# Kernel tuning notes

Measured on AMD Instinct MI355X. Metric: run time of the kernel, lower is better.

## Reference

```python
import jax
import jax.numpy as jnp
from jax import lax

D_MODEL = 2048
BATCH = 1
SEQ = 16384
DEPTH = 2

MLA_HEADS = D_MODEL // 256
MLA_NOPE_DIM = 128
MLA_ROPE_DIM = 64
MLA_V_DIM = 128
Q_LORA = D_MODEL // 4
KV_LORA = D_MODEL // 8
SWA_HEADS = D_MODEL // 256
SWA_KV_HEADS = SWA_HEADS // 4
SWA_HEAD_DIM = 128
WINDOW = 128
Q_BLOCK = 128
ROPE_THETA = 10000.0
MLA_OUT = MLA_HEADS * MLA_V_DIM
SWA_OUT = SWA_HEADS * SWA_HEAD_DIM
D_MIX = MLA_OUT + SWA_OUT
C_Q_END = Q_LORA
C_KV_END = C_Q_END + KV_LORA
K_PE_END = C_KV_END + MLA_ROPE_DIM
Q_S_END = K_PE_END + SWA_HEADS * SWA_HEAD_DIM
K_S_END = Q_S_END + SWA_KV_HEADS * SWA_HEAD_DIM
IN_COLS = K_S_END + SWA_KV_HEADS * SWA_HEAD_DIM
D_FF_DENSE = 5632
N_EXPERTS = 8
TOP_K = 2
D_FF_EXPERT = 7168
MOE_BLOCK = 512
N_DENSE = (DEPTH + 1) // 2
N_MOE = DEPTH // 2
ALPHA = (2 * DEPTH) ** 0.25
BETA = (8 * DEPTH) ** -0.25
LN_EPS = 1e-5
RMS_EPS = 1e-6
NEG_INF = -1e30


def layer_norm(x, g, b):
    xf = x.astype(jnp.float32)
    mu = jnp.mean(xf, axis=-1, keepdims=True)
    var = jnp.mean(jnp.square(xf - mu), axis=-1, keepdims=True)
    y = (xf - mu) * lax.rsqrt(var + LN_EPS) * g.astype(jnp.float32) + b.astype(jnp.float32)
    return y.astype(x.dtype)


def rms_norm(x, g):
    xf = x.astype(jnp.float32)
    y = xf * lax.rsqrt(jnp.mean(jnp.square(xf), axis=-1, keepdims=True) + RMS_EPS) * g.astype(jnp.float32)
    return y.astype(x.dtype)


def rope_tables(seq, dim):
    inv_freq = ROPE_THETA ** (-jnp.arange(0, dim, 2, dtype=jnp.float32) / dim)
    ang = jnp.arange(seq, dtype=jnp.float32)[:, None] * inv_freq[None, :]
    return jnp.cos(ang), jnp.sin(ang)


def apply_rope(t, cos, sin):
    tf = t.astype(jnp.float32)
    t1, t2 = jnp.split(tf, 2, axis=-1)
    c = cos[None, :, None, :]
    s = sin[None, :, None, :]
    return jnp.concatenate([t1 * c - t2 * s, t2 * c + t1 * s], axis=-1).astype(t.dtype)


def mla_attention(q_nope, q_pe, k_nope, k_pe, v):
    B, S, H, _ = q_nope.shape
    nb = S // Q_BLOCK
    scale = (MLA_NOPE_DIM + MLA_ROPE_DIM) ** -0.5
    qn = q_nope.reshape(B, nb, Q_BLOCK, H, MLA_NOPE_DIM).transpose(1, 0, 2, 3, 4)
    qp = q_pe.reshape(B, nb, Q_BLOCK, H, MLA_ROPE_DIM).transpose(1, 0, 2, 3, 4)

    def one_block(args):
        qn_b, qp_b = args
        s = (jnp.einsum('bqhd,bkhd->bhqk', qn_b, k_nope, preferred_element_type=jnp.float32)
             + jnp.einsum('bqhr,bkr->bhqk', qp_b, k_pe, preferred_element_type=jnp.float32)) * scale
        p = jax.nn.softmax(s, axis=-1).astype(v.dtype)
        return jnp.einsum('bhqk,bkhv->bqhv', p, v)

    o = lax.map(one_block, (qn, qp))
    return o.transpose(1, 0, 2, 3, 4).reshape(B, S, H, MLA_V_DIM)


def windowed_sink_gqa(q, k, v, sink):
    B, S, Hq, D = q.shape
    Hkv = k.shape[2]
    G = Hq // Hkv
    nb = S // Q_BLOCK
    qb = q.reshape(B, nb, Q_BLOCK, Hkv, G, D)
    pad = ((0, 0), (Q_BLOCK, Q_BLOCK), (0, 0), (0, 0))
    kp = jnp.pad(k, pad).reshape(B, nb + 2, Q_BLOCK, Hkv, D)
    vp = jnp.pad(v, pad).reshape(B, nb + 2, Q_BLOCK, Hkv, D)
    kb = jnp.concatenate([kp[:, :-2], kp[:, 1:-1], kp[:, 2:]], axis=2)
    vb = jnp.concatenate([vp[:, :-2], vp[:, 1:-1], vp[:, 2:]], axis=2)
    blk = jnp.arange(nb)[:, None] * Q_BLOCK
    qpos = blk + jnp.arange(Q_BLOCK)[None, :]
    kpos = blk - Q_BLOCK + jnp.arange(3 * Q_BLOCK)[None, :]
    mask = ((jnp.abs(qpos[:, :, None] - kpos[:, None, :]) <= WINDOW)
            & (kpos[:, None, :] >= 0) & (kpos[:, None, :] < S))
    s = jnp.einsum('bnqhgd,bnkhd->bnhgqk', qb, kb, preferred_element_type=jnp.float32) * (D ** -0.5)
    s = jnp.where(mask[None, :, None, None, :, :], s, NEG_INF)
    sink_f = sink.astype(jnp.float32).reshape(Hkv, G)[None, None, :, :, None, None]
    m = jnp.maximum(jnp.max(s, axis=-1, keepdims=True), sink_f)
    e = jnp.exp(s - m)
    p = (e / (jnp.sum(e, axis=-1, keepdims=True) + jnp.exp(sink_f - m))).astype(v.dtype)
    o = jnp.einsum('bnhgqk,bnkhd->bnqhgd', p, vb)
    return o.reshape(B, S, Hq, D)


def token_mixer(x, w_in, g_cq, w_qb, g_ckv, w_kvb, sink, g_out_mla, g_out_swa, w_out,
                cos_m, sin_m, cos_s, sin_s):
    B, S, _ = x.shape
    proj = x @ w_in
    c_q, c_kv, k_pe, q_s, k_s, v_s = jnp.split(
        proj, [C_Q_END, C_KV_END, K_PE_END, Q_S_END, K_S_END], axis=-1)
    q = (rms_norm(c_q, g_cq) @ w_qb).reshape(B, S, MLA_HEADS, MLA_NOPE_DIM + MLA_ROPE_DIM)
    q_nope = q[..., :MLA_NOPE_DIM]
    q_pe = apply_rope(q[..., MLA_NOPE_DIM:], cos_m, sin_m)
    kv = (rms_norm(c_kv, g_ckv) @ w_kvb).reshape(B, S, MLA_HEADS, MLA_NOPE_DIM + MLA_V_DIM)
    k_nope = kv[..., :MLA_NOPE_DIM]
    v_m = kv[..., MLA_NOPE_DIM:]
    k_pe = apply_rope(k_pe[:, :, None, :], cos_m, sin_m)[:, :, 0, :]
    o_mla = mla_attention(q_nope, q_pe, k_nope, k_pe, v_m).reshape(B, S, MLA_OUT)
    q_s = apply_rope(q_s.reshape(B, S, SWA_HEADS, SWA_HEAD_DIM), cos_s, sin_s)
    k_s = apply_rope(k_s.reshape(B, S, SWA_KV_HEADS, SWA_HEAD_DIM), cos_s, sin_s)
    v_s = v_s.reshape(B, S, SWA_KV_HEADS, SWA_HEAD_DIM)
    o_swa = windowed_sink_gqa(q_s, k_s, v_s, sink).reshape(B, S, SWA_OUT)
    merged = jnp.concatenate([rms_norm(o_mla, g_out_mla), rms_norm(o_swa, g_out_swa)], axis=-1)
    return merged @ w_out


def swiglu(x, wg, wu, wd):
    return (jax.nn.silu(x @ wg) * (x @ wu)) @ wd


def moe_swiglu(x, w_router, wg, wu, wd):
    B, S, D = x.shape
    N = B * S
    NK = N * TOP_K
    xf = x.reshape(N, D)
    logits = (xf @ w_router).astype(jnp.float32)
    top_l, top_e = lax.top_k(logits, TOP_K)
    gates = jax.nn.softmax(top_l, axis=-1).astype(x.dtype)
    flat_e = top_e.reshape(-1)
    flat_tok = jnp.repeat(jnp.arange(N, dtype=jnp.int32), TOP_K)
    flat_g = gates.reshape(-1)
    order = jnp.argsort(flat_e)
    se, stok, sg = flat_e[order], flat_tok[order], flat_g[order]
    counts = jnp.bincount(flat_e, length=N_EXPERTS)
    offs = jnp.cumsum(counts) - counts
    padded = (counts + MOE_BLOCK - 1) // MOE_BLOCK * MOE_BLOCK
    pad_end = jnp.cumsum(padded)
    pad_offs = pad_end - padded
    dest = pad_offs[se] + jnp.arange(NK, dtype=jnp.int32) - offs[se]
    cap = -(-NK // MOE_BLOCK) * MOE_BLOCK + N_EXPERTS * MOE_BLOCK
    n_blk = cap // MOE_BLOCK
    tok_buf = jnp.zeros((cap,), jnp.int32).at[dest].set(stok)
    gate_buf = jnp.zeros((cap,), x.dtype).at[dest].set(sg)
    blk_e = jnp.minimum(jnp.searchsorted(pad_end, jnp.arange(n_blk) * MOE_BLOCK, side='right'),
                        N_EXPERTS - 1).astype(jnp.int32)
    xs = xf[tok_buf].reshape(n_blk, MOE_BLOCK, D)

    def expert_block(args):
        xb, e = args
        return (jax.nn.silu(xb @ wg[e]) * (xb @ wu[e])) @ wd[e]

    ys = lax.map(expert_block, (xs, blk_e)).reshape(cap, D)
    out = jnp.zeros((N, D), x.dtype).at[tok_buf].add(ys * gate_buf[:, None])
    return out.reshape(B, S, D)


def setup_inputs(seed: int = 0) -> dict:
    key = jax.random.key(seed)
    ks = jax.random.split(key, 24)

    def nrm(k, shape, scale):
        return jax.random.normal(k, shape, jnp.float32) * scale

    def gain(k, shape):
        return 1.0 + 0.02 * jax.random.normal(k, shape, jnp.float32)

    x = jax.random.normal(ks[0], (BATCH, SEQ, D_MODEL), jnp.float32)
    v_cols = SWA_KV_HEADS * SWA_HEAD_DIM
    in_scale = jnp.concatenate([jnp.ones((IN_COLS - v_cols,), jnp.float32),
                                jnp.full((v_cols,), BETA, jnp.float32)])
    w_in = nrm(ks[1], (DEPTH, D_MODEL, IN_COLS), D_MODEL ** -0.5) * in_scale
    g_cq = gain(ks[2], (DEPTH, Q_LORA))
    w_qb = nrm(ks[3], (DEPTH, Q_LORA, MLA_HEADS * (MLA_NOPE_DIM + MLA_ROPE_DIM)), Q_LORA ** -0.5)
    g_ckv = gain(ks[4], (DEPTH, KV_LORA))
    kv_scale = jnp.tile(jnp.concatenate([jnp.ones((MLA_NOPE_DIM,), jnp.float32),
                                         jnp.full((MLA_V_DIM,), BETA, jnp.float32)]), MLA_HEADS)
    w_kvb = nrm(ks[5], (DEPTH, KV_LORA, MLA_HEADS * (MLA_NOPE_DIM + MLA_V_DIM)), KV_LORA ** -0.5) * kv_scale
    sink = nrm(ks[6], (DEPTH, SWA_HEADS), 0.5)
    g_out_mla = gain(ks[7], (DEPTH, MLA_OUT))
    g_out_swa = gain(ks[8], (DEPTH, SWA_OUT))
    w_out = nrm(ks[9], (DEPTH, D_MIX, D_MODEL), D_MIX ** -0.5 * BETA)
    ln1_g = gain(ks[10], (DEPTH, D_MODEL))
    ln1_b = nrm(ks[11], (DEPTH, D_MODEL), 0.02)
    dense_wg = nrm(ks[12], (N_DENSE, D_MODEL, D_FF_DENSE), D_MODEL ** -0.5 * BETA)
    dense_wu = nrm(ks[13], (N_DENSE, D_MODEL, D_FF_DENSE), D_MODEL ** -0.5 * BETA)
    dense_wd = nrm(ks[14], (N_DENSE, D_FF_DENSE, D_MODEL), D_FF_DENSE ** -0.5 * BETA)
    router_w = nrm(ks[15], (N_MOE, D_MODEL, N_EXPERTS), D_MODEL ** -0.5)
    moe_wg = nrm(ks[16], (N_MOE, N_EXPERTS, D_MODEL, D_FF_EXPERT), D_MODEL ** -0.5 * BETA)
    moe_wu = nrm(ks[17], (N_MOE, N_EXPERTS, D_MODEL, D_FF_EXPERT), D_MODEL ** -0.5 * BETA)
    moe_wd = nrm(ks[18], (N_MOE, N_EXPERTS, D_FF_EXPERT, D_MODEL), D_FF_EXPERT ** -0.5 * BETA)
    ln2_g = gain(ks[19], (DEPTH, D_MODEL))
    ln2_b = nrm(ks[20], (DEPTH, D_MODEL), 0.02)
# ... rest of the reference not shown
```

## Files before the change

### kernel.hip

```cpp
#include <hip/hip_runtime.h>
#include <cstdio>
#include <cstdint>

#define LAS __attribute__((address_space(3)))
#define GAS __attribute__((address_space(1)))
typedef unsigned short bf16_t;
typedef short bf16x8 __attribute__((ext_vector_type(8)));
typedef short s16x4 __attribute__((ext_vector_type(4)));
typedef float f32x4 __attribute__((ext_vector_type(4)));
typedef float f32x16 __attribute__((ext_vector_type(16)));
typedef unsigned u32x4 __attribute__((ext_vector_type(4)));
typedef unsigned u32x2 __attribute__((ext_vector_type(2)));

constexpr int S = 16384, D = 2048, DEPTH = 2;
constexpr int IN_COLS = 2368, IN_PAD = 2560, QCOLS = 1536, KVCOLS = 2048, QLORA = 512, KVLORA = 256;
constexpr int FF = 5632, FFE = 7168, NE = 8;
constexpr int MOE_ROWS = 34816;
constexpr float ALPHA = 1.41421356237309515f, LN_EPS = 1e-5f, RMS_EPS = 1e-6f;
constexpr float SCALE_MLA = 0.07216878364870322f, SCALE_SWA = 0.08838834764831845f;

__device__ __forceinline__ unsigned cvt_pk_bf16(float lo, float hi) { unsigned r; asm volatile("v_cvt_pk_bf16_f32 %0, %1, %2" : "=v"(r) : "v"(lo), "v"(hi)); return r; }

__device__ __forceinline__ unsigned pk_fp8x4(float a, float b, float c, float d) { int w = 0; w = __builtin_amdgcn_cvt_pk_fp8_f32(a, b, w, false); w = __builtin_amdgcn_cvt_pk_fp8_f32(c, d, w, true); return (unsigned)w; }
typedef int v6i32 __attribute__((ext_vector_type(6)));
// ... 290 lines not shown
constexpr int RM_BITS = 5;
template <int B = RM_BITS>
__device__ __forceinline__ f32x4 rmant(const f32x4 v) {
    f32x4 r;
#pragma unroll
    for (int i = 0; i < 4; ++i) r[i] = __uint_as_float((__float_as_uint(v[i]) + (1u << (22 - B))) & ~((1u << (23 - B)) - 1u));
    return r;
}

struct EpiInProj {
    static constexpr int MID_T = -1;
    static constexpr bool PERM = true;
    bf16_t *cq, *ckv, *kpe, *qs, *ks, *vs; float *partq, *partkv; const float *cosm, *sinm, *coss, *sins;
    __device__ __forceinline__ void operator()(const f32x4 (&acc)[2][2][4][2], const Unit& u, int wr, int wc, int fr, int fq) const {
        const int row0 = u.pm * BM + wr * 64 + fr;
#pragma unroll
        for (int bj = 0; bj < 2; ++bj) {
            const int tc0 = u.aux * BM + bj * HALF + wc * 32 + fq * 8;
            if (tc0 < 768) {
                bf16_t* base; float* part; int ld, col, ps;
                if (tc0 < 512) { base = cq; ld = 512; col = tc0; part = partq; ps = 16; } else { base = ckv; ld = 256; col = tc0 - 512; part = partkv; ps = 8; }
#pragma unroll
                for (int ai = 0; ai < 2; ++ai)
#pragma unroll
                    for (int m = 0; m < 4; ++m) { const int row = row0 + ai * HALF + m * 16; const f32x4 v0 = acc[ai][bj][m][0], v1 = acc[ai][bj][m][1];
                        *(u32x4*)(base + (size_t)row * ld + col) = pack8(v0, v1);
                        float ss = (v0[0] * v0[0] + v0[1] * v0[1]) + (v0[2] * v0[2] + v0[3] * v0[3]) + (v1[0] * v1[0] + v1[1] * v1[1]) + (v1[2] * v1[2] + v1[3] * v1[3]);
                        ss += __shfl_xor(ss, 16); ss += __shfl_xor(ss, 32);
                        if (fq == 0) part[(size_t)row * ps + (col >> 5)] = ss; }
            } else if (tc0 < 2112) {
                bf16_t* base; const float *ct, *st; int ld, col, half, tw, g;
                if (tc0 < 832) { g = (tc0 - 768) >> 3; base = kpe; ld = 64; col = 4 * g; half = 32; ct = cosm; st = sinm; tw = 32; }
                else if (tc0 < 1856) { const int j = tc0 - 832; g = (j & 127) >> 3; base = qs; ld = 1024; col = (j >> 7) * 128 + 4 * g; half = 64; ct = coss; st = sins; tw = 64; }
                else { const int j = tc0 - 1856; g = (j & 127) >> 3; base = ks; ld = 256; col = (j >> 7) * 128 + 4 * g; half = 64; ct = coss; st = sins; tw = 64; }
#pragma unroll
                for (int ai = 0; ai < 2; ++ai)
#pragma unroll
                    for (int m = 0; m < 4; ++m) { const int row = row0 + ai * HALF + m * 16; const f32x4 x1 = acc[ai][bj][m][0], x2 = acc[ai][bj][m][1];
                        const f32x4 c = *(const f32x4*)(ct + (size_t)row * tw + 4 * g), s = *(const f32x4*)(st + (size_t)row * tw + 4 * g);
                        const f32x4 o1 = x1 * c - x2 * s, o2 = x2 * c + x1 * s;
                        if (tc0 < 832) { unsigned char* kp = (unsigned char*)kpe + (size_t)row * 64 + col;
                            *(unsigned*)kp = pk_fp8x4(o1[0], o1[1], o1[2], o1[3]); *(unsigned*)(kp + 32) = pk_fp8x4(o2[0], o2[1], o2[2], o2[3]); }
                        else { *(u32x2*)(base + (size_t)row * ld + col) = pack4(o1); *(u32x2*)(base + (size_t)row * ld + col + half) = pack4(o2); } }
            } else if (tc0 < 2368) {
                const int col = tc0 - 2112;
#pragma unroll
                for (int ai = 0; ai < 2; ++ai)
#pragma unroll
                    for (int m = 0; m < 4; ++m) { const int row = row0 + ai * HALF + m * 16; *(u32x4*)(vs + (size_t)row * 256 + col) = pack8(acc[ai][bj][m][0], acc[ai][bj][m][1]); }
            }
        }
    }
};
struct EpiQ {
    static constexpr int MID_T = -1;
    static constexpr bool PERM = true;
    bf16_t* q; const float *partq, *cosm, *sinm;
    __device__ __forceinline__ void operator()(const f32x4 (&acc)[2][2][4][2], const Unit& u, int wr, int wc, int fr, int fq) const {
        const int row0 = u.pm * BM + wr * 64 + fr;
        float rs[2][4];
#pragma unroll
        for (int ai = 0; ai < 2; ++ai)
#pragma unroll
            for (int m = 0; m < 4; ++m) { const f32x4* p = (const f32x4*)(partq + (size_t)(row0 + ai * HALF + m * 16) * 16); const f32x4 s = (p[0] + p[1]) + (p[2] + p[3]);
                rs[ai][m] = 1.0f / sqrtf(((s[0] + s[1]) + (s[2] + s[3])) * (1.0f / 512.0f) + RMS_EPS); }
#pragma unroll
        for (int bj = 0; bj < 2; ++bj) {
            const int tc0 = u.aux * BM + bj * HALF + wc * 32 + fq * 8, head = tc0 / 192, j = tc0 - head * 192;
            if (j < 128) {
#pragma unroll
                for (int ai = 0; ai < 2; ++ai)
#pragma unroll
                    for (int m = 0; m < 4; ++m) { const int row = row0 + ai * HALF + m * 16; const f32x4 qa = acc[ai][bj][m][0] * rs[ai][m], qb = acc[ai][bj][m][1] * rs[ai][m];
                        { u32x2 w; w.x = pk_fp8x4(qa[0], qa[1], qa[2], qa[3]); w.y = pk_fp8x4(qb[0], qb[1], qb[2], qb[3]);
                          unsigned char* slot = (unsigned char*)(q + (size_t)row * QCOLS + head * 192); const int jj = j & 63;
                          *(u32x2*)(slot + (j < 64 ? 320 : 128) + jj) = w;
                          const f32x4 da = {__builtin_amdgcn_cvt_f32_fp8((int)w.x, 0), __builtin_amdgcn_cvt_f32_fp8((int)w.x, 1), __builtin_amdgcn_cvt_f32_fp8((int)w.x, 2), __builtin_amdgcn_cvt_f32_fp8((int)w.x, 3)};
                          const f32x4 db = {__builtin_amdgcn_cvt_f32_fp8((int)w.y, 0), __builtin_amdgcn_cvt_f32_fp8((int)w.y, 1), __builtin_amdgcn_cvt_f32_fp8((int)w.y, 2), __builtin_amdgcn_cvt_f32_fp8((int)w.y, 3)};
                          const f32x4 ea = qa + qa - da, eb = qb + qb - db; u32x2 w2; w2.x = pk_fp8x4(ea[0], ea[1], ea[2], ea[3]); w2.y = pk_fp8x4(eb[0], eb[1], eb[2], eb[3]);
                          *(u32x2*)(slot + (j < 64 ? 0 : 64) + jj) = w2; } }
            } else {
                const int g = (j - 128) >> 3, col = head * 192 + 128 + 4 * g;
#pragma unroll
                for (int ai = 0; ai < 2; ++ai)
#pragma unroll
                    for (int m = 0; m < 4; ++m) { const int row = row0 + ai * HALF + m * 16; const f32x4 x1 = acc[ai][bj][m][0] * rs[ai][m], x2 = acc[ai][bj][m][1] * rs[ai][m];
                        const f32x4 c = *(const f32x4*)(cosm + (size_t)row * 32 + 4 * g), s = *(const f32x4*)(sinm + (size_t)row * 32 + 4 * g);
                        const f32x4 r1 = x1 * c - x2 * s, r2 = x2 * c + x1 * s; unsigned char* q8 = (unsigned char*)(q + (size_t)row * QCOLS + head * 192 + 128) + 4 * g;
                        *(unsigned*)q8 = pk_fp8x4(r1[0], r1[1], r1[2], r1[3]); *(unsigned*)(q8 + 32) = pk_fp8x4(r2[0], r2[1], r2[2], r2[3]); }
            }
        }
    }
};
struct EpiKV {
    static constexpr int MID_T = -1;
    static constexpr bool PERM = true;
    bf16_t* kv; const float* partkv; unsigned char* vt; unsigned char* kn8;
    __device__ __forceinline__ void operator()(const f32x4 (&acc)[2][2][4][2], const Unit& u, int wr, int wc, int fr, int fq) const {
        const int row0 = u.pm * BM + wr * 64 + fr;
#pragma unroll
        for (int ai = 0; ai < 2; ++ai)
#pragma unroll
            for (int m = 0; m < 4; ++m) { const int row = row0 + ai * HALF + m * 16; const f32x4* p = (const f32x4*)(partkv + (size_t)row * 8); const f32x4 s = p[0] + p[1];
                const float rs = 1.0f / sqrtf(((s[0] + s[1]) + (s[2] + s[3])) * (1.0f / 256.0f) + RMS_EPS);
                { const f32x4 ka = acc[ai][0][m][0] * rs, kb_ = acc[ai][0][m][1] * rs; const int c = wc * 32 + fq * 8;
                  u32x2 w; w.x = pk_fp8x4(ka[0], ka[1], ka[2], ka[3]); w.y = pk_fp8x4(kb_[0], kb_[1], kb_[2], kb_[3]); *(u32x2*)(kn8 + (size_t)row * 1024 + u.aux * 128 + c) = w; }
                { const f32x4 v0 = acc[ai][1][m][0] * rs, v1 = acc[ai][1][m][1] * rs; const unsigned w0 = pk_fp8x4(v0[0], v0[1], v0[2], v0[3]), w1 = pk_fp8x4(v1[0], v1[1], v1[2], v1[3]);
                  unsigned char* o = vt + ((size_t)(u.aux * 128 + wc * 32 + fq * 8)) * S + row;
#pragma unroll
                  for (int i = 0; i < 4; ++i) { o[(size_t)i * S] = (unsigned char)(w0 >> (8 * i)); o[(size_t)(4 + i) * S] = (unsigned char)(w1 >> (8 * i)); } } }
    }
};
struct EpiResid {
    static constexpr int MID_T = -1;
    static constexpr bool PERM = true;
    const float* xin; float* y; float sc;
    __device__ __forceinline__ void operator()(const f32x4 (&acc)[2][2][4][2], const Unit& u, int wr, int wc, int fr, int fq) const {
        const int row0 = u.pm * BM + wr * 64 + fr;
#pragma unroll
        for (int ai = 0; ai < 2; ++ai)
#pragma unroll
            for (int m = 0; m < 4; ++m) { const size_t ro = (size_t)(row0 + ai * HALF + m * 16) * D;
#pragma unroll
                for (int bj = 0; bj < 2; ++bj) { const size_t o = ro + u.aux * BM + bj * HALF + wc * 32 + fq * 8;
                    const f32x4 a0 = *(const f32x4*)(xin + o), a1 = *(const f32x4*)(xin + o + 4);
                    *(f32x4*)(y + o) = a0 * ALPHA + acc[ai][bj][m][0] * sc; *(f32x4*)(y + o + 4) = a1 * ALPHA + acc[ai][bj][m][1] * sc; }
                asm volatile("" ::: "memory"); }
    }
};
struct EpiResidLN {
    static constexpr int MID_T = -1;
    static constexpr bool PERM = true, PROBE2 = false;
    const float* yin; float* y; float sc; const float* st; const float* g; const float* b;
    __device__ __forceinline__ void operator()(const f32x4 (&acc)[2][2][4][2], const Unit& u, int wr, int wc, int fr, int fq) const {
        const int row0 = u.pm * BM + wr * 64 + fr, col0 = u.aux * BM + wc * 32 + fq * 8;
        f32x4 gg[2][2], bb[2][2];
#pragma unroll
        for (int bj = 0; bj < 2; ++bj)
#pragma unroll
// ... 106 lines not shown
            for (int m = 0; m < 4; ++m)
#pragma unroll
                for (int bj = 0; bj < 2; ++bj) *(u32x4*)(o + (size_t)(row0 + ai * HALF + m * 16) * ld + u.aux * BM + bj * HALF + wc * 32 + fq * 8) = pack8(acc[ai][bj][m][0] * sc, acc[ai][bj][m][1] * sc);
    }
};
struct EpiBf16OutK {
    static constexpr int MID_T = -1;
    static constexpr bool PERM = true;
    bf16_t* o; bf16_t* yp;
    __device__ __forceinline__ void operator()(const f32x4 (&acc)[2][2][4][2], const Unit& u, int wr, int wc, int fr, int fq) const {
        bf16_t* base; int ld;
        if (u.kx) { base = yp + ((size_t)(((u.kx >> 8) & 255) * 128 + (u.kx & 255) - 1) * 256 + wr * 64 + fr) * 256; ld = 256; }
        else { base = o + (size_t)(u.pm * BM + wr * 64 + fr) * D + u.aux * BM; ld = D; }
#pragma unroll
        for (int ai = 0; ai < 2; ++ai)
#pragma unroll
            for (int m = 0; m < 4; ++m)
#pragma unroll
                for (int bj = 0; bj < 2; ++bj) *(u32x4*)(base + (size_t)(ai * HALF + m * 16) * ld + bj * HALF + wc * 32 + fq * 8) = pack8(acc[ai][bj][m][0], acc[ai][bj][m][1]);
    }
};
}

namespace att {
constexpr int NW = 8, QBLK = 32, KVBLK = 64;
constexpr float THR = 8.f;
constexpr int PPITCH = 80;
constexpr int VPITCH = 80;
constexpr float THR8 = 3.f;
constexpr float PK8 = 4.f;
constexpr int SHM_V = KVBLK * 128 * 2, SHM_K = KVBLK * 272, SHM_P = KVBLK * PPITCH;
constexpr int OFF_V = 0, OFF_K = 3 * SHM_V, OFF_P = OFF_K + 2 * SHM_K,     OFF_WS = OFF_P + 2 * SHM_P, OFF_QP = OFF_WS + NW * 64 * 4, SHM_ATTN = OFF_QP + NW * 4096;
typedef LAS const char* lptr;
typedef short v4i16_t __attribute__((ext_vector_type(4)));
#define SBAR() __builtin_amdgcn_sched_barrier(0)
#define PIN(x) asm volatile("" : "+v"(x))
__device__ __forceinline__ int crow(int r, int hi) { return (r & 3) + 8 * (r >> 2) + 4 * hi; }
__device__ __forceinline__ bf16x8 ldk(lptr p) { return *(const LAS bf16x8*)p; }
__device__ __forceinline__ s16x4 vtr(lptr p) { return __builtin_bit_cast(s16x4, __builtin_amdgcn_ds_read_tr16_b64_v4i16((LAS v4i16_t*)p)); }
__device__ __forceinline__ int v_st(int k, int c) { const int kk = (k & ~0xC) | ((k & 4) << 1) | ((k & 8) >> 1); return ((kk >> 3) * 4 + (c >> 5)) * 512 + ((kk & 7) * 32 + (c & 31)) * 2; }
__device__ __forceinline__ int v_rd_base(int lane) { return ((lane & 3) << 3) | (((lane >> 2) & 3) << 6) | (((lane >> 4) & 1) << 5) | (((lane >> 5) & 1) << 8); }
__device__ __forceinline__ bf16x8 pk4(float a0, float a1, float a2, float a3, float a4, float a5, float a6, float a7) {
  const unsigned x0 = cvt_pk_bf16(a0, a1), x1 = cvt_pk_bf16(a2, a3), y0 = cvt_pk_bf16(a4, a5), y1 = cvt_pk_bf16(a6, a7);
  auto r0 = __builtin_amdgcn_permlane32_swap(x0, y0, false, false); auto r1 = __builtin_amdgcn_permlane32_swap(x1, y1, false, false);
  u32x4 w = {r0[0], r1[0], r0[1], r1[1]}; return __builtin_bit_cast(bf16x8, w);
}
constexpr int PD = 2;
constexpr int KP8 = 144;
template <bool R8> __device__ __forceinline__ bf16x8 kfrag(lptr kb, int n) { const int d0 = n >> 1, h = n & 1; return R8 ? ldk(kb + h * (32 * KP8) + d0 * 32) : ldk(kb + h * (32 * 272) + d0 * 32); }
typedef int v8i32_t __attribute__((ext_vector_type(8)));
__device__ __forceinline__ v8i32_t cat8(const bf16x8 a, const bf16x8 b) { return __builtin_bit_cast(v8i32_t, __builtin_shufflevector(__builtin_bit_cast(u32x4, a), __builtin_bit_cast(u32x4, b), 0, 1, 2, 3, 4, 5, 6, 7)); }
template <int NQ, bool DO_QK, bool DO_FIN>
__device__ __forceinline__ void phaseA(f32x16& C0, f32x16& C1, const f32x16& P0, const f32x16& P1, float alphaP, float& l_reg, bf16x8 (&pa)[4],
                                       lptr kb, lptr pb, const bf16x8 (&q0)[2], const bf16x8 (&q1)[2], const bf16x8 (&rq)[2], const bf16x8 (&qr)[8]) {
  constexpr bool R8 = NQ > 8;
  constexpr int NN = R8 ? 0 : 16, NF = R8 ? 6 : 16;
  float s0 = 0.f, s1 = 0.f, s2 = 0.f, s3 = 0.f;
  bf16x8 f[NN + PD]; bf16x8 fa[6][2]; u32x4 pw[2] = {};
  auto afrag = [&](int i, bf16x8 (&d)[2]) { const int blk = i >> 1, h = i & 1; const lptr p = blk < 2 ? kb + h * (32 * KP8) + blk * 64 : pb + h * (32 * PPITCH); d[0] = ldk(p); d[1] = ldk(p + 16); };
  if (DO_QK) {
    if (R8) { afrag(0, fa[0]); afrag(1, fa[1]); }
    else {
#pragma unroll
      for (int n = 0; n < PD; ++n) f[n] = kfrag<false>(kb, n);
    }
  }
#pragma unroll
  for (int n = 0; n < NF; ++n) {
    if (DO_QK) {
      if (R8) {
        if (n + 2 < 6) afrag(n + 2, fa[n + 2]);
        const int blk = n >> 1;
        const v8i32_t b = blk == 0 ? cat8(q0[0], q0[1]) : blk == 1 ? cat8(q1[0], q1[1]) : cat8(rq[0], rq[1]);
        const v8i32_t a = cat8(fa[n][0], fa[n][1]);
        if (n == 0)            C0 = __builtin_amdgcn_mfma_scale_f32_32x32x64_f8f6f4(a, b, f32x16{}, 0, 0, 0, 0x7F7F7F7F, 0, 0x7F7F7F7F);
        else if (n == 1)       C1 = __builtin_amdgcn_mfma_scale_f32_32x32x64_f8f6f4(a, b, f32x16{}, 0, 0, 0, 0x7F7F7F7F, 0, 0x7F7F7F7F);
        else if ((n & 1) == 0) C0 = __builtin_amdgcn_mfma_scale_f32_32x32x64_f8f6f4(a, b, C0, 0, 0, 0, 0x7F7F7F7F, 0, 0x7F7F7F7F);
        else                   C1 = __builtin_amdgcn_mfma_scale_f32_32x32x64_f8f6f4(a, b, C1, 0, 0, 0, 0x7F7F7F7F, 0, 0x7F7F7F7F);
      } else {
        if (n + PD < NN) f[n + PD] = kfrag<false>(kb, n + PD);
        const bf16x8 qf = qr[n >> 1];
        if (n == 0)            C0 = __builtin_amdgcn_mfma_f32_32x32x16_bf16(f[n], qf, f32x16{}, 0, 0, 0);
        else if (n == 1)       C1 = __builtin_amdgcn_mfma_f32_32x32x16_bf16(f[n], qf, f32x16{}, 0, 0, 0);
        else if ((n & 1) == 0) C0 = __builtin_amdgcn_mfma_f32_32x32x16_bf16(f[n], qf, C0, 0, 0, 0);
        else                   C1 = __builtin_amdgcn_mfma_f32_32x32x16_bf16(f[n], qf, C1, 0, 0, 0);
      }
    }
    if (DO_FIN) {
#pragma unroll
      for (int e = n * 32 / NF; e < (n + 1) * 32 / NF; ++e) { const float v = e < 16 ? P0[e & 15] : P1[e & 15]; if ((e & 3) == 0) s0 += v; else if ((e & 3) == 1) s1 += v; else if ((e & 3) == 2) s2 += v; else s3 += v; }
      PIN(s0); PIN(s1); PIN(s2); PIN(s3);
      if (R8) {
        if (n == NF / 8 || n == 3 * NF / 8 || n == 5 * NF / 8 || n == 7 * NF / 8) {
          const int m = (n == NF / 8) ? 0 : (n == 3 * NF / 8) ? 1 : (n == 5 * NF / 8) ? 2 : 3;
          const unsigned X = pk_fp8x4(P0[4 * m], P0[4 * m + 1], P0[4 * m + 2], P0[4 * m + 3]), Y = pk_fp8x4(P1[4 * m], P1[4 * m + 1], P1[4 * m + 2], P1[4 * m + 3]);
          auto r = __builtin_amdgcn_permlane32_swap(X, Y, false, false);
          pw[m >> 1][2 * (m & 1)] = r[0]; pw[m >> 1][2 * (m & 1) + 1] = r[1]; PIN(pw[m >> 1]);
          if (m == 1) pa[0] = __builtin_bit_cast(bf16x8, pw[0]);
          if (m == 3) pa[1] = __builtin_bit_cast(bf16x8, pw[1]);
        }
      } else {
      if (n == NF / 8)     { pa[0] = pk4(P0[0], P0[1], P0[2], P0[3], P0[4], P0[5], P0[6], P0[7]); PIN(pa[0]); }
      if (n == 3 * NF / 8) { pa[1] = pk4(P0[8], P0[9], P0[10], P0[11], P0[12], P0[13], P0[14], P0[15]); PIN(pa[1]); }
      if (n == 5 * NF / 8) { pa[2] = pk4(P1[0], P1[1], P1[2], P1[3], P1[4], P1[5], P1[6], P1[7]); PIN(pa[2]); }
      if (n == 7 * NF / 8) { pa[3] = pk4(P1[8], P1[9], P1[10], P1[11], P1[12], P1[13], P1[14], P1[15]); PIN(pa[3]); }
      }
    }
    SBAR();
  }
  if (DO_FIN) { float ps = (s0 + s1) + (s2 + s3); auto rr = __builtin_amdgcn_permlane32_swap(__float_as_uint(ps), __float_as_uint(ps), false, false);
    ps = __uint_as_float(rr[0]) + __uint_as_float(rr[1]); l_reg = l_reg * alphaP + ps; }
}
template <bool R8, bool MASK, bool DO_PV, bool DO_SM>
__device__ __forceinline__ void phaseB(f32x16 (&o)[4], const bf16x8 (&pa)[4], f32x16& C0, f32x16& C1, float& m_reg, float& alpha, lptr vb, float Cs, float thr_raw, int qi, int k0, int hi) {
  s16x4 vl[16 + PD], vh[16 + PD]; bf16x8 fa[4][2];
  if (DO_PV && !R8) {
#pragma unroll
    for (int n = 0; n < PD; ++n) { const int d0 = n & 3, ks = n >> 2; vl[n] = vtr(vb + d0 * 512 + ks * 4096); vh[n] = vtr(vb + d0 * 512 + ks * 4096 + 2048); }
  }
  if (DO_PV && R8) { fa[0][0] = ldk(vb); fa[0][1] = ldk(vb + 16); }
  float mx = -3.0e38f, mnC = 0.f;
#pragma unroll
  for (int n = 0; n < 16; ++n) {
    if (DO_PV && R8) {
      if ((n & 3) == 1 && n < 12) { const int db = (n >> 2) + 1; fa[db][0] = ldk(vb + db * 32 * VPITCH); fa[db][1] = ldk(vb + db * 32 * VPITCH + 16); }
      if ((n & 3) == 0) { const int db = n >> 2; o[db] = __builtin_amdgcn_mfma_scale_f32_32x32x64_f8f6f4(cat8(fa[db][0], fa[db][1]), cat8(pa[0], pa[1]), o[db], 0, 0, 0, 0x7F7F7F7F, 0, 0x7F7F7F7F); }
    }
    if (DO_PV && !R8) {
      const int d0 = n & 3, ks = n >> 2;
      if (n + PD < 16) { const int d1 = (n + PD) & 3, k1 = (n + PD) >> 2; vl[n + PD] = vtr(vb + d1 * 512 + k1 * 4096); vh[n + PD] = vtr(vb + d1 * 512 + k1 * 4096 + 2048); }
      const bf16x8 vf = (bf16x8){vl[n][0], vl[n][1], vl[n][2], vl[n][3], vh[n][0], vh[n][1], vh[n][2], vh[n][3]};
      o[d0] = __builtin_amdgcn_mfma_f32_32x32x16_bf16(pa[ks], vf, o[d0], 0, 0, 0);
    }
    if (DO_SM) {
      if (n < 4) {
#pragma unroll
        for (int e = n * 8; e < n * 8 + 8; ++e) {
          if (MASK) { const int d = qi - (k0 + (e < 16 ? 0 : 32) + crow(e & 15, hi)); if (d > 128 || d < -128) { if (e < 16) C0[e & 15] = -1e30f; else C1[e & 15] = -1e30f; } }
          mx = fmaxf(mx, e < 16 ? C0[e & 15] : C1[e & 15]); }
        PIN(mx);
      } else if (n == 4) {
        auto rr = __builtin_amdgcn_permlane32_swap(__float_as_uint(mx), __float_as_uint(mx), false, false);
        const float pmax = fmaxf(__uint_as_float(rr[0]), __uint_as_float(rr[1]));
        const bool keep = __all(pmax - m_reg <= thr_raw);
        const float mn = keep ? m_reg : fmaxf(m_reg, pmax);
        alpha = __builtin_amdgcn_exp2f((m_reg - mn) * Cs); m_reg = mn; mnC = -mn * Cs + (R8 ? PK8 : 0.f); PIN(alpha); PIN(mnC);
      } else {
#pragma unroll
        for (int e = (n - 5) * 32 / 11; e < (n - 4) * 32 / 11; ++e) {
          if (e < 16) C0[e] = __builtin_amdgcn_exp2f(fmaf(C0[e], Cs, mnC)); else C1[e - 16] = __builtin_amdgcn_exp2f(fmaf(C1[e - 16], Cs, mnC)); }
        if ((n - 5) * 32 / 11 < 16) PIN(C0); if ((n - 4) * 32 / 11 > 16) PIN(C1);
      }
    }
    SBAR();
  }
}

template <int DQK, bool MASK, int LDQ, int LDK, int LDP, int LDV, int LDO>
__device__ __forceinline__ void attn_body(const bf16_t* __restrict__ Qb, const bf16_t* __restrict__ Kb, const unsigned char* __restrict__ Kn8, const bf16_t* __restrict__ Pb, const bf16_t* __restrict__ Vb,
                                          bf16_t* __restrict__ Ob, float* __restrict__ ssq, int q0, int kstart, int NT, float scale, float sink_raw, LAS char* lds) {
  constexpr int NQ = DQK / 16;
  constexpr bool R8 = NQ > 8;
  const float Cs = scale * 1.4426950408889634f, thr_raw = (R8 ? THR8 : THR) / scale;
  const int tid = tid_opaque(), wid = tid >> 6, lane = tid & 63, r32 = lane & 31, hi = lane >> 5;
  LAS char* V_lds = lds + OFF_V; LAS char* K_lds = lds + OFF_K; LAS char* P_lds = lds + OFF_P;
  LAS float* ws = (LAS float*)(lds + OFF_WS) + wid * 64; LAS float* li_l = ws; LAS float* al_l = ws + 32;
  float m_reg = MASK ? sink_raw : -1e30f, l_reg = MASK ? 1.f : 0.f; f32x16 o[4] = {}; bf16x8 qr[8];
  const bf16_t* Qw = Qb + (long)(wid * QBLK + r32) * LDQ + hi * 8;
  LAS char* Qp = lds + OFF_QP + wid * 4096 + lane * 16;
  if (NQ <= 8) {
#pragma unroll
    for (int d0 = 0; d0 < 8; ++d0) qr[d0] = *reinterpret_cast<const bf16x8*>(Qw + d0 * 16);
  }
  bf16x8 rq[2] = {}, qa0[2] = {}, qa1[2] = {}, qb0[2] = {}, qb1[2] = {};
  if (NQ > 8) {
    const unsigned char* q8 = (const unsigned char*)(Qb + (long)(wid * QBLK + r32) * LDQ) + hi * 32;
    rq[0]  = *reinterpret_cast<const bf16x8*>(q8 + 256); rq[1]  = *reinterpret_cast<const bf16x8*>(q8 + 272);
    qa0[0] = *reinterpret_cast<const bf16x8*>(q8 + 320); qa0[1] = *reinterpret_cast<const bf16x8*>(q8 + 336);
    qa1[0] = *reinterpret_cast<const bf16x8*>(q8 + 128); qa1[1] = *reinterpret_cast<const bf16x8*>(q8 + 144);
    qb0[0] = *reinterpret_cast<const bf16x8*>(q8);       qb0[1] = *reinterpret_cast<const bf16x8*>(q8 + 16);
    qb1[0] = *reinterpret_cast<const bf16x8*>(q8 + 64);  qb1[1] = *reinterpret_cast<const bf16x8*>(q8 + 80);
  }
  const int sr = tid >> 4, sc = (tid & 15) * 8, vst0 = v_st(sr, sc), vst1 = v_st(32 + sr, sc);
  const int pr = tid >> 3, pc = (tid & 7) * 8;
  const lptr kb0 = R8 ? (lptr)K_lds + r32 * KP8 + hi * 32 : (lptr)K_lds + r32 * 272 + hi * 16, pb0 = (lptr)P_lds + r32 * PPITCH + hi * 32, vb0 = R8 ? (lptr)V_lds + r32 * VPITCH + hi * 32 : (lptr)V_lds + v_rd_base(lane);
  const int qi = q0 + wid * QBLK + r32;
  bf16x8 vs0, vs1, ks0, ks1; u32x2 ps0;
  const unsigned voff0 = sr * LDV + sc, voff1 = (32 + sr) * LDV + sc, koff0 = sr * LDK + sc, koff1 = (32 + sr) * LDK + sc, poff = pr * LDP + pc, voff8 = (unsigned)(tid >> 2) * LDV + (tid & 3) * 16, koff8 = pr * LDK + 64 + pc;
#define SLOAD(k0) do { const bf16_t* Kt = Kb + (long)(k0) * LDK; \
    if (R8) { vs0 = *reinterpret_cast<const bf16x8*>((const unsigned char*)Vb + (long)(k0) + voff8); } \
    else { const bf16_t* Vt = Vb + (long)(k0) * LDV; vs0 = *reinterpret_cast<const bf16x8*>(Vt + voff0); vs1 = *reinterpret_cast<const bf16x8*>(Vt + voff1); } \
    if (R8) { ks0 = *reinterpret_cast<const bf16x8*>(Kn8 + (long)((k0) + pr) * 1024 + pc * 2); } \
    else { ks0 = *reinterpret_cast<const bf16x8*>(Kt + koff0); ks1 = *reinterpret_cast<const bf16x8*>(Kt + koff1); } \
    if (NQ > 8) { const unsigned char* Pt = (const unsigned char*)Pb + (long)(k0) * LDP; ps0 = *reinterpret_cast<const u32x2*>(Pt + poff); } } while (0)
#define SWRITE(kb_, vo_) do { if (R8) { *(LAS bf16x8*)(V_lds + (vo_) + (tid >> 2) * VPITCH + (tid & 3) * 16) = vs0; } else { *(LAS bf16x8*)(V_lds + (vo_) + vst0) = vs0; *(LAS bf16x8*)(V_lds + (vo_) + vst1) = vs1; } \
    if (R8) { *(LAS bf16x8*)(K_lds + (kb_) * SHM_K + pr * KP8 + pc * 2) = ks0; } \
    else { *(LAS bf16x8*)(K_lds + (kb_) * SHM_K + sr * 272 + sc * 2) = ks0; *(LAS bf16x8*)(K_lds + (kb_) * SHM_K + (32 + sr) * 272 + sc * 2) = ks1; } \
    if (NQ > 8) *(LAS u32x2*)(P_lds + (kb_) * SHM_P + pr * PPITCH + pc) = ps0; } while (0)
#define SWAIT() asm volatile("s_waitcnt vmcnt(0)" ::: "memory")
#define RESC(a) do { if (__any((a) < 1.f)) { if (R8) { _Pragma("unroll") for (int d = 0; d < 4; ++d) o[d] *= (a); } else { if (hi == 0) al_l[r32] = (a); asm volatile("s_waitcnt lgkmcnt(0)" ::: "memory"); \
    _Pragma("unroll") for (int d = 0; d < 4; ++d) _Pragma("unroll") for (int r = 0; r < 16; ++r) o[d][r] *= al_l[crow(r, hi)]; } } } while (0)
#define ROTV() do { const int t_ = vprev; vprev = vcur; vcur = vnext; vnext = t_; } while (0)
  f32x16 pA0, pA1, pB0, pB1; float alA = 1.f, alB = 1.f; bf16x8 pa[4];
  int vprev = 0, vcur = SHM_V, vnext = 2 * SHM_V;
  SLOAD(kstart); SWAIT(); SWRITE(0, 0); __syncthreads();
  SLOAD(kstart + KVBLK);
  phaseA<NQ, true, false>(pA0, pA1, pA0, pA1, 1.f, l_reg, pa, kb0, pb0, qa0, qa1, rq, qr);
  SWAIT(); SWRITE(1, SHM_V);
  phaseB<R8, MASK, false, true>(o, pa, pA0, pA1, m_reg, alA, vb0, Cs, thr_raw, qi, kstart, hi);
  __syncthreads();
  for (int j = 1; j + 1 < NT; j += 2) {
    SBAR(); SLOAD(kstart + (j + 1) * KVBLK); SBAR();
    phaseA<NQ, true, true>(pB0, pB1, pA0, pA1, alA, l_reg, pa, kb0 + SHM_K, pb0 + SHM_P, qb0, qb1, rq, qr);
    SWAIT(); SWRITE(0, vnext);
    phaseB<R8, MASK, true, true>(o, pa, pB0, pB1, m_reg, alB, vb0 + vprev, Cs, thr_raw, qi, kstart + j * KVBLK, hi);
    RESC(alB); ROTV(); __syncthreads();
    SBAR(); if (j + 2 < NT) SLOAD(kstart + (j + 2) * KVBLK); SBAR();
    phaseA<NQ, true, true>(pA0, pA1, pB0, pB1, alB, l_reg, pa, kb0, pb0, qa0, qa1, rq, qr);
    if (j + 2 < NT) { SWAIT(); SWRITE(1, vnext); }
    phaseB<R8, MASK, true, true>(o, pa, pA0, pA1, m_reg, alA, vb0 + vprev, Cs, thr_raw, qi, kstart + (j + 1) * KVBLK, hi);
    RESC(alA); ROTV(); __syncthreads();
  }
  SBAR(); phaseA<NQ, true, true>(pB0, pB1, pA0, pA1, alA, l_reg, pa, kb0 + SHM_K, pb0 + SHM_P, qb0, qb1, rq, qr);
  phaseB<R8, MASK, true, true>(o, pa, pB0, pB1, m_reg, alB, vb0 + vprev, Cs, thr_raw, qi, kstart + (NT - 1) * KVBLK, hi);
  RESC(alB); ROTV();
  phaseA<NQ, false, true>(pA0, pA1, pB0, pB1, alB, l_reg, pa, kb0, pb0, qa0, qa1, rq, qr);
  phaseB<R8, MASK, true, false>(o, pa, pA0, pA1, m_reg, alA, vb0 + vprev, Cs, thr_raw, qi, 0, hi);
  if (R8) {
    const float rl = __builtin_amdgcn_rcpf(l_reg); float sq = 0.f; bf16_t* Orow = Ob + (long)(wid * QBLK + r32) * LDO + 4 * hi;
#pragma unroll
    for (int db = 0; db < 4; ++db)
#pragma unroll
      for (int g = 0; g < 4; ++g) { const float v0 = o[db][4 * g] * rl, v1 = o[db][4 * g + 1] * rl, v2 = o[db][4 * g + 2] * rl, v3 = o[db][4 * g + 3] * rl; sq += (v0 * v0 + v1 * v1) + (v2 * v2 + v3 * v3);
        u32x2 w; w.x = cvt_pk_bf16(v0, v1); w.y = cvt_pk_bf16(v2, v3); *(u32x2*)(Orow + db * 32 + 8 * g) = w; }
    auto rr = __builtin_amdgcn_permlane32_swap(__float_as_uint(sq), __float_as_uint(sq), false, false); sq = __uint_as_float(rr[0]) + __uint_as_float(rr[1]);
    if (hi == 0) ssq[(long)(wid * QBLK + r32) * 16] = sq;
  } else {
  if (hi == 0) li_l[r32] = l_reg; asm volatile("s_waitcnt lgkmcnt(0)" ::: "memory");
  bf16_t* Ow = Ob + (long)(wid * QBLK) * LDO;
#pragma unroll
  for (int r = 0; r < 16; ++r) { const int orow = crow(r, hi); const float rl = __builtin_amdgcn_rcpf(li_l[orow]); float sq = 0.f;
#pragma unroll
    for (int d0 = 0; d0 < 4; ++d0) { const float v = o[d0][r] * rl; sq += v * v; Ow[(long)orow * LDO + d0 * 32 + r32] = (bf16_t)(cvt_pk_bf16(v, v) & 0xffffu); }
#pragma unroll
    for (int s = 1; s < 32; s <<= 1) sq += __shfl_xor(sq, s);
    if (r32 == 0) ssq[(long)(wid * QBLK + orow) * 16] = sq; }
  }
  __syncthreads();
#undef SLOAD
#undef SWRITE
#undef SWAIT
#undef RESC
#undef ROTV
}
#undef SBAR
#undef PIN
}

constexpr int NWAVES = 8;
#ifndef PROBE_ATT
#define PROBE_ATT 1
#endif
#ifndef PROBE_PRO
#define PROBE_PRO 1
#endif
#ifndef PROBE_MOEUP
#define PROBE_MOEUP 1
#endif
constexpr int RING_BYTES = 133120;
constexpr int MISC_OFF = 139264, LDS_BYTES = 147456;
static_assert(att::SHM_ATTN <= MISC_OFF && RING_BYTES <= MISC_OFF, "LDS map");
constexpr int NPHASE = 21;

__device__ const float INVF[64] = {
 1.000000000e+00f, 8.659643531e-01f, 7.498942018e-01f, 6.493816376e-01f, 5.623413324e-01f, 4.869675338e-01f, 4.216965139e-01f, 3.651741147e-01f, 3.162277639e-01f, 2.738419771e-01f, 2.371373773e-01f, 2.053525001e-01f, 1.778279394e-01f, 1.539926529e-01f, 1.333521456e-01f, 1.154781953e-01f,
 1.000000015e-01f, 8.659642935e-02f, 7.498942316e-02f, 6.493816525e-02f, 5.623413250e-02f, 4.869675264e-02f, 4.216964915e-02f, 3.651741147e-02f, 3.162277490e-02f, 2.738419548e-02f, 2.371373773e-02f, 2.053525113e-02f, 1.778279431e-02f, 1.539926510e-02f, 1.333521400e-02f, 1.154781971e-02f,
 9.999999776e-03f, 8.659643121e-03f, 7.498942316e-03f, 6.493816152e-03f, 5.623413250e-03f, 4.869675264e-03f, 4.216964822e-03f, 3.651741194e-03f, 3.162277630e-03f, 2.738419687e-03f, 2.371373819e-03f, 2.053525066e-03f, 1.778279431e-03f, 1.539926510e-03f, 1.333521446e-03f, 1.154782018e-03f,
 1.000000047e-03f, 8.659643354e-04f, 7.498941850e-04f, 6.493816036e-04f, 5.623413017e-04f, 4.869675322e-04f, 4.216965172e-04f, 3.651741135e-04f, 3.162277571e-04f, 2.738419571e-04f, 2.371373703e-04f, 2.053525095e-04f, 1.778279402e-04f, 1.539926598e-04f, 1.333521504e-04f, 1.154782003e-04f };

struct Args { const float* in[21]; float* out; unsigned char* ws; int ph_lo, ph_hi; };
// ... 539 lines not shown
```

Baseline: 4.923 ms.

## Prescale MLA queries by softmax scale and fold max subtraction into MFMA accumulator init

The MLA query epilogue now multiplies q by softmax scale times log2(e) times 8, and the QK MFMA compensates through a changed block scale on the operand. The R8 softmax path then carries a running offset vector Ci into the first MFMA accumulator, so scores come out already max-shifted in the log2 domain and exp2 is applied directly without a per-element fma. Rescaling is applied to C0/C1/Ci only when the new max exceeds a threshold. This removes a multiply-add per score element but puts extra register pressure on the kernel and changes the fp8 quantisation range of q.

```diff
diff --git a/kernel.hip b/kernel.hip
--- a/kernel.hip
+++ b/kernel.hip
@@ -366,6 +366,7 @@
         }
     }
 };
+constexpr float QPRE = SCALE_MLA * 1.4426950408889634f * 8.f;
 struct EpiQ {
     static constexpr int MID_T = -1;
     static constexpr bool PERM = true;
@@ -385,7 +386,7 @@
 #pragma unroll
                 for (int ai = 0; ai < 2; ++ai)
 #pragma unroll
-                    for (int m = 0; m < 4; ++m) { const int row = row0 + ai * HALF + m * 16; const f32x4 qa = acc[ai][bj][m][0] * rs[ai][m], qb = acc[ai][bj][m][1] * rs[ai][m];
+                    for (int m = 0; m < 4; ++m) { const int row = row0 + ai * HALF + m * 16; const f32x4 qa = acc[ai][bj][m][0] * (rs[ai][m] * QPRE), qb = acc[ai][bj][m][1] * (rs[ai][m] * QPRE);
                         { u32x2 w; w.x = pk_fp8x4(qa[0], qa[1], qa[2], qa[3]); w.y = pk_fp8x4(qb[0], qb[1], qb[2], qb[3]);
                           unsigned char* slot = (unsigned char*)(q + (size_t)row * QCOLS + head * 192); const int jj = j & 63;
                           *(u32x2*)(slot + (j < 64 ? 320 : 128) + jj) = w;
@@ -398,7 +399,7 @@
 #pragma unroll
                 for (int ai = 0; ai < 2; ++ai)
 #pragma unroll
-                    for (int m = 0; m < 4; ++m) { const int row = row0 + ai * HALF + m * 16; const f32x4 x1 = acc[ai][bj][m][0] * rs[ai][m], x2 = acc[ai][bj][m][1] * rs[ai][m];
+                    for (int m = 0; m < 4; ++m) { const int row = row0 + ai * HALF + m * 16; const f32x4 x1 = acc[ai][bj][m][0] * (rs[ai][m] * QPRE), x2 = acc[ai][bj][m][1] * (rs[ai][m] * QPRE);
                         const f32x4 c = *(const f32x4*)(cosm + (size_t)row * 32 + 4 * g), s = *(const f32x4*)(sinm + (size_t)row * 32 + 4 * g);
                         const f32x4 r1 = x1 * c - x2 * s, r2 = x2 * c + x1 * s; unsigned char* q8 = (unsigned char*)(q + (size_t)row * QCOLS + head * 192 + 128) + 4 * g;
                         *(unsigned*)q8 = pk_fp8x4(r1[0], r1[1], r1[2], r1[3]); *(unsigned*)(q8 + 32) = pk_fp8x4(r2[0], r2[1], r2[2], r2[3]); }
@@ -611,7 +612,7 @@
 __device__ __forceinline__ v8i32_t cat8(const bf16x8 a, const bf16x8 b) { return __builtin_bit_cast(v8i32_t, __builtin_shufflevector(__builtin_bit_cast(u32x4, a), __builtin_bit_cast(u32x4, b), 0, 1, 2, 3, 4, 5, 6, 7)); }
 template <int NQ, bool DO_QK, bool DO_FIN>
 __device__ __forceinline__ void phaseA(f32x16& C0, f32x16& C1, const f32x16& P0, const f32x16& P1, float alphaP, float& l_reg, bf16x8 (&pa)[4],
-                                       lptr kb, lptr pb, const bf16x8 (&q0)[2], const bf16x8 (&q1)[2], const bf16x8 (&rq)[2], const bf16x8 (&qr)[8]) {
+                                       lptr kb, lptr pb, const bf16x8 (&q0)[2], const bf16x8 (&q1)[2], const bf16x8 (&rq)[2], const bf16x8 (&qr)[8], const f32x16& Ci) {
   constexpr bool R8 = NQ > 8;
   constexpr int NN = R8 ? 0 : 16, NF = R8 ? 6 : 16;
   float s0 = 0.f, s1 = 0.f, s2 = 0.f, s3 = 0.f;
@@ -632,10 +633,10 @@
         const int blk = n >> 1;
         const v8i32_t b = blk == 0 ? cat8(q0[0], q0[1]) : blk == 1 ? cat8(q1[0], q1[1]) : cat8(rq[0], rq[1]);
         const v8i32_t a = cat8(fa[n][0], fa[n][1]);
-        if (n == 0)            C0 = __builtin_amdgcn_mfma_scale_f32_32x32x64_f8f6f4(a, b, f32x16{}, 0, 0, 0, 0x7F7F7F7F, 0, 0x7F7F7F7F);
-        else if (n == 1)       C1 = __builtin_amdgcn_mfma_scale_f32_32x32x64_f8f6f4(a, b, f32x16{}, 0, 0, 0, 0x7F7F7F7F, 0, 0x7F7F7F7F);
-        else if ((n & 1) == 0) C0 = __builtin_amdgcn_mfma_scale_f32_32x32x64_f8f6f4(a, b, C0, 0, 0, 0, 0x7F7F7F7F, 0, 0x7F7F7F7F);
-        else                   C1 = __builtin_amdgcn_mfma_scale_f32_32x32x64_f8f6f4(a, b, C1, 0, 0, 0, 0x7F7F7F7F, 0, 0x7F7F7F7F);
+        if (n == 0)            C0 = __builtin_amdgcn_mfma_scale_f32_32x32x64_f8f6f4(a, b, Ci, 0, 0, 0, 0x7F7F7F7F, 0, 0x7C7C7C7C);
+        else if (n == 1)       C1 = __builtin_amdgcn_mfma_scale_f32_32x32x64_f8f6f4(a, b, Ci, 0, 0, 0, 0x7F7F7F7F, 0, 0x7C7C7C7C);
+        else if ((n & 1) == 0) C0 = __builtin_amdgcn_mfma_scale_f32_32x32x64_f8f6f4(a, b, C0, 0, 0, 0, 0x7F7F7F7F, 0, 0x7C7C7C7C);
+        else                   C1 = __builtin_amdgcn_mfma_scale_f32_32x32x64_f8f6f4(a, b, C1, 0, 0, 0, 0x7F7F7F7F, 0, 0x7C7C7C7C);
       } else {
         if (n + PD < NN) f[n + PD] = kfrag<false>(kb, n + PD);
         const bf16x8 qf = qr[n >> 1];
@@ -671,7 +672,7 @@
     ps = __uint_as_float(rr[0]) + __uint_as_float(rr[1]); l_reg = l_reg * alphaP + ps; }
 }
 template <bool R8, bool MASK, bool DO_PV, bool DO_SM>
-__device__ __forceinline__ void phaseB(f32x16 (&o)[4], const bf16x8 (&pa)[4], f32x16& C0, f32x16& C1, float& m_reg, float& alpha, lptr vb, float Cs, float thr_raw, int qi, int k0, int hi) {
+__device__ __forceinline__ void phaseB(f32x16 (&o)[4], const bf16x8 (&pa)[4], f32x16& C0, f32x16& C1, float& m_reg, float& alpha, lptr vb, float Cs, float thr_raw, int qi, int k0, int hi, f32x16& Ci) {
   s16x4 vl[16 + PD], vh[16 + PD]; bf16x8 fa[4][2];
   if (DO_PV && !R8) {
 #pragma unroll
@@ -698,6 +699,13 @@
           if (MASK) { const int d = qi - (k0 + (e < 16 ? 0 : 32) + crow(e & 15, hi)); if (d > 128 || d < -128) { if (e < 16) C0[e & 15] = -1e30f; else C1[e & 15] = -1e30f; } }
           mx = fmaxf(mx, e < 16 ? C0[e & 15] : C1[e & 15]); }
         PIN(mx);
+      } else if (n == 4 && R8) {
+        auto rr = __builtin_amdgcn_permlane32_swap(__float_as_uint(mx), __float_as_uint(mx), false, false);
+        const float pmax = fmaxf(__uint_as_float(rr[0]), __uint_as_float(rr[1]));
+        const bool keep = DO_PV ? __all(pmax <= PK8 + THR8 * 1.4426950408889634f) : false;
+        alpha = 1.f;
+        if (!keep) { const float d = DO_PV ? fmaxf(pmax - PK8, 0.f) : pmax - PK8; alpha = DO_PV ? __builtin_amdgcn_exp2f(-d) : 1.f; C0 -= d; C1 -= d; Ci -= d; }
+        PIN(alpha);
       } else if (n == 4) {
         auto rr = __builtin_amdgcn_permlane32_swap(__float_as_uint(mx), __float_as_uint(mx), false, false);
         const float pmax = fmaxf(__uint_as_float(rr[0]), __uint_as_float(rr[1]));
@@ -707,7 +715,8 @@
       } else {
 #pragma unroll
         for (int e = (n - 5) * 32 / 11; e < (n - 4) * 32 / 11; ++e) {
-          if (e < 16) C0[e] = __builtin_amdgcn_exp2f(fmaf(C0[e], Cs, mnC)); else C1[e - 16] = __builtin_amdgcn_exp2f(fmaf(C1[e - 16], Cs, mnC)); }
+          if (R8) { if (e < 16) C0[e] = __builtin_amdgcn_exp2f(C0[e]); else C1[e - 16] = __builtin_amdgcn_exp2f(C1[e - 16]); }
+          else { if (e < 16) C0[e] = __builtin_amdgcn_exp2f(fmaf(C0[e], Cs, mnC)); else C1[e - 16] = __builtin_amdgcn_exp2f(fmaf(C1[e - 16], Cs, mnC)); } }
         if ((n - 5) * 32 / 11 < 16) PIN(C0); if ((n - 4) * 32 / 11 > 16) PIN(C1);
       }
     }
@@ -760,31 +769,31 @@
 #define RESC(a) do { if (__any((a) < 1.f)) { if (R8) { _Pragma("unroll") for (int d = 0; d < 4; ++d) o[d] *= (a); } else { if (hi == 0) al_l[r32] = (a); asm volatile("s_waitcnt lgkmcnt(0)" ::: "memory"); \
     _Pragma("unroll") for (int d = 0; d < 4; ++d) _Pragma("unroll") for (int r = 0; r < 16; ++r) o[d][r] *= al_l[crow(r, hi)]; } } } while (0)
 #define ROTV() do { const int t_ = vprev; vprev = vcur; vcur = vnext; vnext = t_; } while (0)
-  f32x16 pA0, pA1, pB0, pB1; float alA = 1.f, alB = 1.f; bf16x8 pa[4];
+  f32x16 pA0, pA1, pB0, pB1; float alA = 1.f, alB = 1.f; bf16x8 pa[4]; f32x16 Ci = {};
   int vprev = 0, vcur = SHM_V, vnext = 2 * SHM_V;
   SLOAD(kstart); SWAIT(); SWRITE(0, 0); __syncthreads();
   SLOAD(kstart + KVBLK);
-  phaseA<NQ, true, false>(pA0, pA1, pA0, pA1, 1.f, l_reg, pa, kb0, pb0, qa0, qa1, rq, qr);
+  phaseA<NQ, true, false>(pA0, pA1, pA0, pA1, 1.f, l_reg, pa, kb0, pb0, qa0, qa1, rq, qr, Ci);
   SWAIT(); SWRITE(1, SHM_V);
-  phaseB<R8, MASK, false, true>(o, pa, pA0, pA1, m_reg, alA, vb0, Cs, thr_raw, qi, kstart, hi);
+  phaseB<R8, MASK, false, true>(o, pa, pA0, pA1, m_reg, alA, vb0, Cs, thr_raw, qi, kstart, hi, Ci);
   __syncthreads();
   for (int j = 1; j + 1 < NT; j += 2) {
     SBAR(); SLOAD(kstart + (j + 1) * KVBLK); SBAR();
-    phaseA<NQ, true, true>(pB0, pB1, pA0, pA1, alA, l_reg, pa, kb0 + SHM_K, pb0 + SHM_P, qb0, qb1, rq, qr);
+    phaseA<NQ, true, true>(pB0, pB1, pA0, pA1, alA, l_reg, pa, kb0 + SHM_K, pb0 + SHM_P, qb0, qb1, rq, qr, Ci);
     SWAIT(); SWRITE(0, vnext);
-    phaseB<R8, MASK, true, true>(o, pa, pB0, pB1, m_reg, alB, vb0 + vprev, Cs, thr_raw, qi, kstart + j * KVBLK, hi);
+    phaseB<R8, MASK, true, true>(o, pa, pB0, pB1, m_reg, alB, vb0 + vprev, Cs, thr_raw, qi, kstart + j * KVBLK, hi, Ci);
     RESC(alB); ROTV(); __syncthreads();
     SBAR(); if (j + 2 < NT) SLOAD(kstart + (j + 2) * KVBLK); SBAR();
-    phaseA<NQ, true, true>(pA0, pA1, pB0, pB1, alB, l_reg, pa, kb0, pb0, qa0, qa1, rq, qr);
+    phaseA<NQ, true, true>(pA0, pA1, pB0, pB1, alB, l_reg, pa, kb0, pb0, qa0, qa1, rq, qr, Ci);
     if (j + 2 < NT) { SWAIT(); SWRITE(1, vnext); }
-    phaseB<R8, MASK, true, true>(o, pa, pA0, pA1, m_reg, alA, vb0 + vprev, Cs, thr_raw, qi, kstart + (j + 1) * KVBLK, hi);
+    phaseB<R8, MASK, true, true>(o, pa, pA0, pA1, m_reg, alA, vb0 + vprev, Cs, thr_raw, qi, kstart + (j + 1) * KVBLK, hi, Ci);
     RESC(alA); ROTV(); __syncthreads();
   }
-  SBAR(); phaseA<NQ, true, true>(pB0, pB1, pA0, pA1, alA, l_reg, pa, kb0 + SHM_K, pb0 + SHM_P, qb0, qb1, rq, qr);
-  phaseB<R8, MASK, true, true>(o, pa, pB0, pB1, m_reg, alB, vb0 + vprev, Cs, thr_raw, qi, kstart + (NT - 1) * KVBLK, hi);
+  SBAR(); phaseA<NQ, true, true>(pB0, pB1, pA0, pA1, alA, l_reg, pa, kb0 + SHM_K, pb0 + SHM_P, qb0, qb1, rq, qr, Ci);
+  phaseB<R8, MASK, true, true>(o, pa, pB0, pB1, m_reg, alB, vb0 + vprev, Cs, thr_raw, qi, kstart + (NT - 1) * KVBLK, hi, Ci);
   RESC(alB); ROTV();
-  phaseA<NQ, false, true>(pA0, pA1, pB0, pB1, alB, l_reg, pa, kb0, pb0, qa0, qa1, rq, qr);
-  phaseB<R8, MASK, true, false>(o, pa, pA0, pA1, m_reg, alA, vb0 + vprev, Cs, thr_raw, qi, 0, hi);
+  phaseA<NQ, false, true>(pA0, pA1, pB0, pB1, alB, l_reg, pa, kb0, pb0, qa0, qa1, rq, qr, Ci);
+  phaseB<R8, MASK, true, false>(o, pa, pA0, pA1, m_reg, alA, vb0 + vprev, Cs, thr_raw, qi, 0, hi, Ci);
   if (R8) {
     const float rl = __builtin_amdgcn_rcpf(l_reg); float sq = 0.f; bf16_t* Orow = Ob + (long)(wid * QBLK + r32) * LDO + 4 * hi;
 #pragma unroll
```

Measured after the change: 4.841 ms, median of 3. About the same (-1.7%).
